# Performance work log

Hardware: AMD Instinct MI355X
Metric: run time of the kernel (lower is better)

## Reference

```python
import jax, jax.numpy as jnp
from jax import lax

D_MODEL = 1024
BATCH = 8
SEQ = 4096
DEPTH = 2
DEC_BATCH = 16
DEC_SEQ = 32
PAST_LEN = 1024

EXPAND = 2
MIX_WIDTH = EXPAND * D_MODEL
N_A_LAYERS = DEPTH // 2
N_B_LAYERS = DEPTH - N_A_LAYERS
RWKV_HEAD = 64
RWKV_HEADS = MIX_WIDTH // RWKV_HEAD
DECAY_RANK = 64
ICLR_RANK = 64
SB_HEAD = 128
SB_HEADS = MIX_WIDTH // SB_HEAD
BLOCK_Q = 128
RMS_EPS = 1e-6
GN_EPS = 64e-5
L2_EPS = 1e-12


def rms_norm(x, g):
    xf = x.astype(jnp.float32)
    y = xf * lax.rsqrt(jnp.mean(xf * xf, axis=-1, keepdims=True) + RMS_EPS)
    return y.astype(x.dtype) * g


def ada_modulate(x, c, g, w_ada, b_ada):
    shift, scale, gate = jnp.split(c @ w_ada + b_ada, 3, axis=-1)
    h = rms_norm(x, g) * (1 + scale[:, None]) + shift[:, None]
    return h, gate[:, None]


def l2_normalize(x):
    xf = x.astype(jnp.float32)
    return (xf * lax.rsqrt(jnp.sum(xf * xf, axis=-1, keepdims=True) + L2_EPS)).astype(x.dtype)


def rwkv7_recurrence(r, decay, k, v, kk, a, s0):
    def step(s, inp):
        r_t, w_t, k_t, v_t, kk_t, a_t = inp
        s_kk = jnp.einsum('bhvk,bhk->bhv', s, kk_t)
        s = (s * w_t[:, :, None, :]
             - s_kk[..., None] * (kk_t * a_t)[:, :, None, :]
             + v_t[..., None] * k_t[:, :, None, :])
        return s, jnp.einsum('bhvk,bhk->bhv', s, r_t)
    xs = tuple(jnp.swapaxes(t.astype(jnp.float32), 0, 1) for t in (r, decay, k, v, kk, a))
    s_fin, ys = lax.scan(step, s0.astype(jnp.float32), xs)
    return jnp.swapaxes(ys, 0, 1).astype(v.dtype), s_fin.astype(s0.dtype)


def rwkv7_layer(x, c, shift_prev, s0, norm_g, ada_w, ada_b, w_in, mu_in, mu_w, mu_a,
                w0, w1, w2, a0, a1, a2, k_k, k_a, r_k, ln_g, ln_b, w_out):
    B, T, _ = x.shape
    h, gate = ada_modulate(x, c, norm_g, ada_w, ada_b)
    h_prev = jnp.concatenate([shift_prev[:, None].astype(h.dtype), h[:, :-1]], axis=1)
    dx = h_prev - h
    w_mu = (w_in.reshape(D_MODEL, 4, MIX_WIDTH) * mu_in.T[:, :, None]).reshape(D_MODEL, 4 * MIX_WIDTH)
    proj = jnp.concatenate([h, dx], axis=-1) @ jnp.concatenate([w_in, w_mu], axis=0)
    r, k, v, z = jnp.split(proj, 4, axis=-1)
    xw = h + dx * mu_w
    xa = h + dx * mu_a
    w_log = -jax.nn.softplus(-(w0 + jnp.tanh(xw @ w1) @ w2)) - 0.5
    decay = jnp.exp(-jnp.exp(w_log.astype(jnp.float32)))
    a = jax.nn.sigmoid(a0 + (xa @ a1) @ a2)
    heads = lambda t: t.reshape(B, T, RWKV_HEADS, RWKV_HEAD)
    r, k, v, a, decay = heads(r), heads(k), heads(v), heads(a), heads(decay)
    kk = l2_normalize(k * k_k.reshape(RWKV_HEADS, RWKV_HEAD))
    k = k * (1 + (a - 1) * k_a.reshape(RWKV_HEADS, RWKV_HEAD))
    y, s_new = rwkv7_recurrence(r, decay, k, v, kk, a, s0)
    yf = y.astype(jnp.float32)
    mean = jnp.mean(yf, axis=-1, keepdims=True)
    var = jnp.mean(jnp.square(yf - mean), axis=-1, keepdims=True)
    y = ((yf - mean) * lax.rsqrt(var + GN_EPS)).astype(y.dtype)
    y = y * ln_g.reshape(RWKV_HEADS, RWKV_HEAD) + ln_b.reshape(RWKV_HEADS, RWKV_HEAD)
    y = y + jnp.sum(r * k * r_k, axis=-1, keepdims=True) * v
    y = y.reshape(B, T, MIX_WIDTH) * jax.nn.silu(z)
    return x + gate * (y @ w_out), h[:, -1], s_new


def head_rms(x, g):
    xf = x.astype(jnp.float32)
    y = xf * lax.rsqrt(jnp.mean(xf * xf, axis=-1, keepdims=True) + RMS_EPS)
    return y.astype(x.dtype) * g


def shared_kv(x_mid, kv_norm_g, kv_w, k_gain):
    B, T, _ = x_mid.shape
    k, v = jnp.split(rms_norm(x_mid, kv_norm_g) @ kv_w, 2, axis=-1)
    k = head_rms(k.reshape(B, T, SB_HEADS, SB_HEAD), k_gain)
    return k, v.reshape(B, T, SB_HEADS, SB_HEAD)


def sb_block(q, k, v, q_start):
    Tq, Tk = q.shape[1], k.shape[1]
    z = jnp.einsum('bqhd,bkhd->bhqk', q, k).astype(jnp.float32) * (SB_HEAD ** -0.5)
    q_pos = q_start + jnp.arange(Tq)
    k_pos = jnp.arange(Tk)
    mask = k_pos[None, :] < q_pos[:, None]
    log_stay = jnp.where(mask, jax.nn.log_sigmoid(-z), 0.0)
    tail = lax.cumsum(log_stay, axis=3, reverse=True) - log_stay
    weights = jnp.where(mask, jnp.exp(jax.nn.log_sigmoid(z) + tail), 0.0)
    return jnp.einsum('bhqk,bkhd->bqhd', weights.astype(v.dtype), v)


def sb_sweep(q, k, v, offset):
    T = q.shape[1]
    outs = []
    for s in range(0, T, BLOCK_Q):
        e = min(s + BLOCK_Q, T)
        outs.append(sb_block(q[:, s:e], k[:, :offset + e], v[:, :offset + e], offset + s))
    return jnp.concatenate(outs, axis=1)


def sb_layer(x, c, k_all, v_all, offset, norm_g, ada_w, ada_b, w_in, q_gain, w_out):
    B, T, _ = x.shape
    h, gate = ada_modulate(x, c, norm_g, ada_w, ada_b)
    q, z = jnp.split(h @ w_in, 2, axis=-1)
    q = head_rms(q.reshape(B, T, SB_HEADS, SB_HEAD), q_gain)
    o = sb_sweep(q, k_all, v_all, offset).reshape(B, T, MIX_WIDTH)
    return x + gate * ((o * jax.nn.silu(z)) @ w_out)


def trunk(x, c, past_k, past_v, shift0, wkv0, p):
    new_shift, new_wkv = [], []
    k_new = v_new = k_all = v_all = None
    offset = 0 if past_k is None else past_k.shape[1]
    for layer in range(DEPTH):
        if layer < N_A_LAYERS:
            i = layer
            x, sh, s = rwkv7_layer(
                x, c, shift0[i], wkv0[i], p['a_norm_g'][i], p['a_ada_w'][i], p['a_ada_b'][i],
                p['a_w_in'][i], p['a_mu_in'][i], p['a_mu_w'][i], p['a_mu_a'][i],
                p['a_w0'][i], p['a_w1'][i], p['a_w2'][i], p['a_a0'][i], p['a_a1'][i], p['a_a2'][i],
                p['a_k_k'][i], p['a_k_a'][i], p['a_r_k'][i], p['a_ln_g'][i], p['a_ln_b'][i],
                p['a_w_out'][i])
            new_shift.append(sh)
            new_wkv.append(s)
            if layer == N_A_LAYERS - 1:
                k_new, v_new = shared_kv(x, p['kv_norm_g'], p['kv_w'], p['k_gain'])
                if past_k is None:
                    k_all, v_all = k_new, v_new
                else:
                    k_all = jnp.concatenate([past_k.astype(k_new.dtype), k_new], axis=1)
                    v_all = jnp.concatenate([past_v.astype(v_new.dtype), v_new], axis=1)
        else:
            j = layer - N_A_LAYERS
            x = sb_layer(x, c, k_all, v_all, offset, p['b_norm_g'][j], p['b_ada_w'][j],
                         p['b_ada_b'][j], p['b_w_in'][j], p['b_q_gain'][j], p['b_w_out'][j])
    return x, k_new, v_new, jnp.stack(new_wkv), jnp.stack(new_shift)


def setup_inputs(seed: int = 0) -> dict:
    key = jax.random.key(seed)
    ks = iter(jax.random.split(key, 48))
    f32 = jnp.float32
    nrm = lambda shape, s: jax.random.normal(next(ks), shape, f32) * s
    uni = lambda shape: jax.random.uniform(next(ks), shape, f32)
    D, E, NA, NB = D_MODEL, MIX_WIDTH, N_A_LAYERS, N_B_LAYERS
    return {
        'x_prompt': nrm((BATCH, SEQ, D), 1.0),
        'x_sample': nrm((DEC_BATCH, DEC_SEQ, D), 1.0),
        'cache_k': nrm((DEC_BATCH, PAST_LEN, SB_HEADS, SB_HEAD), 1.0),
        'cache_v': nrm((DEC_BATCH, PAST_LEN, SB_HEADS, SB_HEAD), 1.0),
        'state_wkv': nrm((NA, DEC_BATCH, RWKV_HEADS, RWKV_HEAD, RWKV_HEAD), RWKV_HEAD ** -0.5),
        'state_shift': nrm((NA, DEC_BATCH, D), 1.0),
        'c_prompt': nrm((BATCH, D), 1.0),
        'c_sample': nrm((DEC_BATCH, D), 1.0),
        'a_norm_g': 1.0 + nrm((NA, D), 0.05),
        'a_ada_w': nrm((NA, D, 3 * D), 0.5 * D ** -0.5),
        'a_ada_b': nrm((NA, 3 * D), 0.01),
        'a_w_in': nrm((NA, D, 4 * E), D ** -0.5),
        'a_mu_in': uni((NA, 4, D)),
        'a_mu_w': uni((NA, D)),
        'a_mu_a': uni((NA, D)),
        'a_w0': nrm((NA, E), 0.5),
        'a_w1': nrm((NA, D, DECAY_RANK), D ** -0.5),
        'a_w2': nrm((NA, DECAY_RANK, E), 0.5 * DECAY_RANK ** -0.5),
        'a_a0': nrm((NA, E), 0.5),
        'a_a1': nrm((NA, D, ICLR_RANK), D ** -0.5),
        'a_a2': nrm((NA, ICLR_RANK, E), 0.5 * ICLR_RANK ** -0.5),
        'a_k_k': 0.85 + nrm((NA, E), 0.05),
        'a_k_a': 1.0 + nrm((NA, E), 0.05),
        'a_r_k': nrm((NA, RWKV_HEADS, RWKV_HEAD), 0.1),
        'a_ln_g': 1.0 + nrm((NA, E), 0.05),
        'a_ln_b': nrm((NA, E), 0.01),
        'a_w_out': nrm((NA, E, D), E ** -0.5),
        'kv_norm_g': 1.0 + nrm((D,), 0.05),
        'kv_w': nrm((D, 2 * E), D ** -0.5),
        'k_gain': 1.0 + nrm((SB_HEAD,), 0.05),
        'b_norm_g': 1.0 + nrm((NB, D), 0.05),
        'b_ada_w': nrm((NB, D, 3 * D), 0.5 * D ** -0.5),
        'b_ada_b': nrm((NB, 3 * D), 0.01),
        'b_w_in': nrm((NB, D, 2 * E), D ** -0.5),
        'b_q_gain': 1.0 + nrm((NB, SB_HEAD), 0.05),
        'b_w_out': nrm((NB, E, D), E ** -0.5),
    }


def reference(x_prompt, x_sample, cache_k, cache_v, state_wkv, state_shift, c_prompt, c_sample,
              a_norm_g, a_ada_w, a_ada_b, a_w_in, a_mu_in, a_mu_w, a_mu_a, a_w0, a_w1, a_w2,
              a_a0, a_a1, a_a2, a_k_k, a_k_a, a_r_k, a_ln_g, a_ln_b, a_w_out,
              kv_norm_g, kv_w, k_gain,
              b_norm_g, b_ada_w, b_ada_b, b_w_in, b_q_gain, b_w_out):
    p = dict(a_norm_g=a_norm_g, a_ada_w=a_ada_w, a_ada_b=a_ada_b, a_w_in=a_w_in, a_mu_in=a_mu_in,
             a_mu_w=a_mu_w, a_mu_a=a_mu_a, a_w0=a_w0, a_w1=a_w1, a_w2=a_w2, a_a0=a_a0,
             a_a1=a_a1, a_a2=a_a2, a_k_k=a_k_k, a_k_a=a_k_a, a_r_k=a_r_k, a_ln_g=a_ln_g,
             a_ln_b=a_ln_b, a_w_out=a_w_out, kv_norm_g=kv_norm_g, kv_w=kv_w, k_gain=k_gain,
             b_norm_g=b_norm_g, b_ada_w=b_ada_w, b_ada_b=b_ada_b, b_w_in=b_w_in,
             b_q_gain=b_q_gain, b_w_out=b_w_out)
    bp = x_prompt.shape[0]
    shift0_p = jnp.zeros((N_A_LAYERS, bp, D_MODEL), x_prompt.dtype)
    wkv0_p = jnp.zeros((N_A_LAYERS, bp, RWKV_HEADS, RWKV_HEAD, RWKV_HEAD), x_prompt.dtype)
    y_prompt, k_prompt, v_prompt, wkv_prompt, shift_prompt = trunk(
        x_prompt, c_prompt, None, None, shift0_p, wkv0_p, p)
    y_sample, k_sample, v_sample, wkv_sample, shift_sample = trunk(
        x_sample, c_sample, cache_k, cache_v, state_shift, state_wkv, p)
    return (y_prompt, y_sample, k_prompt, v_prompt, wkv_prompt, shift_prompt,
            k_sample, v_sample, wkv_sample, shift_sample)
```

## Files before the change

kernel.hip:

```cpp
#include <hip/hip_runtime.h>
#include <hip/hip_cooperative_groups.h>
#include <cstdio>
namespace cg = cooperative_groups;

typedef unsigned short u16;
typedef short bf16x8 __attribute__((ext_vector_type(8)));
typedef short s16x4 __attribute__((ext_vector_type(4)));
typedef float f32x4 __attribute__((ext_vector_type(4)));
typedef float f32x2 __attribute__((ext_vector_type(2)));
typedef __bf16 bf16x2_t __attribute__((ext_vector_type(2)));

#define DEV __device__ __forceinline__

#define NTOK 33280
#define TP 32768
#define NTHREADS 512

#define OFF_Y_P 0
#define OFF_Y_S 33554432
#define OFF_K_P 34078720
#define OFF_V_P 101187584
#define OFF_WKV_P 168296448
#define OFF_SH_P 169345024
#define OFF_K_S 169353216
// ... 48 lines not shown
template <int CTRL>
DEV float dppf(float x) {
  return __int_as_float(__builtin_amdgcn_update_dpp(0, __float_as_int(x), CTRL, 0xf, 0xf, true));
}
DEV float red4(float x) { x += dppf<0xB1>(x); x += dppf<0x4E>(x); return x; }
DEV float red8(float x) { x = red4(x); x += dppf<0x141>(x); return x; }
DEV float red16(float x) { x = red8(x); x += dppf<0x140>(x); return x; }
DEV float wave_sum(float x) {
#pragma unroll
  for (int o = 32; o >= 1; o >>= 1) x += __shfl_xor(x, o);
  return x;
}


#define SCHED_SLOT_OFF 147440
DEV unsigned* sched_ctr(const Params& p, int phase_slot) { return (unsigned*)(p.ws + WS_CTR) + (phase_slot * 8 + (blockIdx.x & 7)) * 16; }
DEV int sched_first(unsigned* ctr, char* smem) {
  int* slot = (int*)(smem + SCHED_SLOT_OFF);
  __syncthreads();
  if (threadIdx.x == 0) *slot = (int)atomicAdd(ctr, 1u);
  __syncthreads();
  return *slot;
}

DEV void group_sync(unsigned* bar, unsigned target) {
  __syncthreads();
  if (threadIdx.x == 0) {
    __hip_atomic_fetch_add(bar, 1u, __ATOMIC_RELAXED, __HIP_MEMORY_SCOPE_AGENT);
    while (__hip_atomic_load(bar, __ATOMIC_RELAXED, __HIP_MEMORY_SCOPE_AGENT) < target) __builtin_amdgcn_s_sleep(2);
  }
  __syncthreads();
// ... 112 lines not shown
#pragma unroll
        for (int i = 0; i < 4; ++i)
#pragma unroll
          for (int j = 0; j < 4; ++j) acc[i][j] = __builtin_amdgcn_mfma_f32_16x16x32_bf16(bfr[j], af[i], acc[i][j], 0, 0, 0);
      }
    }
    if (kt + 1 < nk) G_STORE(st ^ 1, kt + 1);
    __syncthreads();
  }
#undef G_LOAD
#undef G_XFORM
#undef G_STORE
}


#define G2_STAGE_BYTES 65536
template <int AMODE>
DEV void gemm_main256(f32x4 (&acc)[8][4], const u16* __restrict__ A, int lda, const u16* __restrict__ Bt, int ldb, int nk,
                      int m0, int n0, const float* __restrict__ mu, const u16* __restrict__ SH, char* smem) {
  const int tid = threadIdx.x, lane = tid & 63, wid = tid >> 6, wr = wid >> 2, wc = wid & 3, fr = lane & 15, fq = lane >> 4;
  const int lrow = tid >> 3, lch = tid & 7;
#pragma unroll
  for (int i = 0; i < 8; ++i)
#pragma unroll
    for (int j = 0; j < 4; ++j) acc[i][j] = (f32x4){0.f, 0.f, 0.f, 0.f};
  const int arow = 4 * lrow;
  const u16* pa0 = A + (size_t)(m0 + arow) * lda + lch * 8;
  const u16* pp0 = nullptr;
  if (AMODE != 0) pp0 = seq_start(m0 + arow) ? SH + seq_of(m0 + arow) * 1024 + lch * 8 : pa0 - lda;
  const u16* pb0 = Bt + (size_t)(n0 + lrow) * ldb + lch * 8;
  const size_t bstr = (size_t)64 * ldb;
  const int woffB = lrow * 128 + ((lch ^ ((lrow >> 1) & 7)) << 4);
  const int woffA0 = (arow + 0) * 128 + ((lch ^ (((arow + 0) >> 1) & 7)) << 4);
  const int woffA1 = (arow + 1) * 128 + ((lch ^ (((arow + 1) >> 1) & 7)) << 4);
  const int woffA2 = (arow + 2) * 128 + ((lch ^ (((arow + 2) >> 1) & 7)) << 4);
  const int woffA3 = (arow + 3) * 128 + ((lch ^ (((arow + 3) >> 1) & 7)) << 4);
  uint4 ra0, ra1, ra2, ra3, rp0, rb0, rb1, rb2, rb3;
  float4 mu0, mu1;
  rp0 = make_uint4(0, 0, 0, 0);
  mu0 = mu1 = make_float4(0, 0, 0, 0);

#define H_LOAD(kt)                                                                     \
  {                                                                                    \
    const int k0_ = (kt) * 64;                                                         \
    ra0 = *(const uint4*)(pa0 + k0_); ra1 = *(const uint4*)(pa0 + lda + k0_);          \
    ra2 = *(const uint4*)(pa0 + 2 * lda + k0_); ra3 = *(const uint4*)(pa0 + 3 * lda + k0_); \
    if (AMODE == 1) rp0 = *(const uint4*)(pp0 + k0_);                                  \
    rb0 = *(const uint4*)(pb0 + k0_); rb1 = *(const uint4*)(pb0 + bstr + k0_);         \
    rb2 = *(const uint4*)(pb0 + 2 * bstr + k0_); rb3 = *(const uint4*)(pb0 + 3 * bstr + k0_); \
  }
#define H_XFORM(dst, a_, p_)                                                           \
  {                                                                                    \
    if (AMODE == 0) dst = a_;                                                          \
    else {                                                                             \
      float h_[8], q_[8]; unpack8(a_, h_); unpack8(p_, q_);                            \
      dst.x = pack2(h_[0] + mu0.x * (q_[0] - h_[0]), h_[1] + mu0.y * (q_[1] - h_[1])); \
      dst.y = pack2(h_[2] + mu0.z * (q_[2] - h_[2]), h_[3] + mu0.w * (q_[3] - h_[3])); \
      dst.z = pack2(h_[4] + mu1.x * (q_[4] - h_[4]), h_[5] + mu1.y * (q_[5] - h_[5])); \
      dst.w = pack2(h_[6] + mu1.z * (q_[6] - h_[6]), h_[7] + mu1.w * (q_[7] - h_[7])); \
    }                                                                                  \
  }
#define H_STORE(stage, kt)                                                             \
  {                                                                                    \
    char* sA_ = smem + (stage) * G2_STAGE_BYTES; char* sB_ = sA_ + 32768;              \
    uint4 v_;                                                                          \
    if (AMODE == 1) { mu0 = *(const float4*)(muL + (kt) * 64 + lch * 8); mu1 = *(const float4*)(muL + (kt) * 64 + lch * 8 + 4); } \
    H_XFORM(v_, ra0, rp0); *(uint4*)(sA_ + woffA0) = v_;                               \
    H_XFORM(v_, ra1, ra0); *(uint4*)(sA_ + woffA1) = v_;                               \
    H_XFORM(v_, ra2, ra1); *(uint4*)(sA_ + woffA2) = v_;                               \
    H_XFORM(v_, ra3, ra2); *(uint4*)(sA_ + woffA3) = v_;                               \
    *(uint4*)(sB_ + woffB) = rb0; *(uint4*)(sB_ + woffB + 64 * 128) = rb1;             \
    *(uint4*)(sB_ + woffB + 128 * 128) = rb2; *(uint4*)(sB_ + woffB + 192 * 128) = rb3; \
  }
  const float* muL = (const float*)(smem + 2 * G2_STAGE_BYTES);
  if (AMODE == 1) {
    if (tid < 256) *(float4*)(smem + 2 * G2_STAGE_BYTES + tid * 16) = *(const float4*)(mu + tid * 4);
    __syncthreads();
  }
  H_LOAD(0);
  H_STORE(0, 0);
  __syncthreads();
  const int rsw = (fr >> 1) & 7;
  for (int kt = 0; kt < nk; ++kt) {
    const int st = kt & 1;
    if (kt + 1 < nk) H_LOAD(kt + 1);
    __builtin_amdgcn_sched_barrier(0);
    {
      const char* sA = smem + st * G2_STAGE_BYTES;
      const char* sB = sA + 32768;
#pragma unroll
      for (int kk = 0; kk < 2; ++kk) {
        bf16x8 bfr[4];
        const int cho = ((kk * 4 + fq) ^ rsw) << 4;
#pragma unroll
        for (int j = 0; j < 4; ++j) bfr[j] = *(const bf16x8*)(sB + (wc * 64 + j * 16 + fr) * 128 + cho);
#pragma unroll
        for (int i = 0; i < 8; ++i) {
          const bf16x8 af = *(const bf16x8*)(sA + (wr * 128 + i * 16 + fr) * 128 + cho);
#pragma unroll
          for (int j = 0; j < 4; ++j) acc[i][j] = __builtin_amdgcn_mfma_f32_16x16x32_bf16(bfr[j], af, acc[i][j], 0, 0, 0);
        }
      }
    }
    if (kt + 1 < nk) H_STORE(st ^ 1, kt + 1);
    __syncthreads();
  }
#undef H_LOAD
#undef H_XFORM
#undef H_STORE
}

DEV void transpose_tile(const float* __restrict__ src, int N, int k0, int n0, const float* __restrict__ scale, u16* __restrict__ dst,
                        int dstride, int drow0, int dcol0, char* smem) {
  float* tile = (float*)smem;
  const int tid = threadIdx.x;
#pragma unroll
  for (int i = 0; i < 2; ++i) {
    int kl = (tid >> 4) + 32 * i, n4 = (tid & 15) * 4;
    float4 v = *(const float4*)(src + (size_t)(k0 + kl) * N + n0 + n4);
    float s = scale ? scale[k0 + kl] : 1.0f;
    tile[kl * 65 + n4 + 0] = v.x * s; tile[kl * 65 + n4 + 1] = v.y * s;
    tile[kl * 65 + n4 + 2] = v.z * s; tile[kl * 65 + n4 + 3] = v.w * s;
  }
  __syncthreads();
// ... 105 lines not shown
    for (int i = 0; i < 4; ++i) {
      const int c = lane * 4 + 256 * i;
      float4 gg = *(const float4*)(g + c), sh = *(const float4*)(md + c), sc = *(const float4*)(md + 1024 + c);
      float4 h;
      h.x = v[i].x * rstd * gg.x * (1.f + sc.x) + sh.x;
      h.y = v[i].y * rstd * gg.y * (1.f + sc.y) + sh.y;
      h.z = v[i].z * rstd * gg.z * (1.f + sc.z) + sh.z;
      h.w = v[i].w * rstd * gg.w * (1.f + sc.w) + sh.w;
      uint2 o; o.x = pack2(h.x, h.y); o.y = pack2(h.z, h.w);
      *(uint2*)(H0 + (size_t)t * 1024 + c) = o;
      if (last) *(float4*)(so + c) = h;
    }
  }
}

DEV void phase_proj0(const Params& p, char* smem) {
  const int tid = threadIdx.x, lane = tid & 63, wid = tid >> 6, fr = lane & 15, fq = lane >> 4;
  char* ws = p.ws;
  const u16* H0 = (const u16*)(ws + WS_H0);
  const u16* SH = (const u16*)(ws + WS_SH);
  u16* T = (u16*)(ws + WS_T);
  unsigned* ctr = sched_ctr(p, 0);
  const int xcd = blockIdx.x & 7;
  int nxt;
  for (int li = sched_first(ctr, smem); li < 17 + 520; li = sched_commit(nxt, smem)) {
    nxt = sched_prefetch(ctr);
    if (li < 17) {
      const int lmt = xcd + 8 * li;
      if (lmt >= 130) continue;
      const int m0 = lmt * 256;
      {
        const int wr = wid >> 1, wc = wid & 1;
        f32x4 acc[4][4];
        gemm_main<2>(acc, H0, 1024, (const u16*)(ws + WS_L1T), 2048, 32, m0, 0, nullptr, SH, smem);
#pragma unroll
        for (int i = 0; i < 4; ++i)
#pragma unroll
          for (int j = 0; j < 4; ++j) {
            const int m = m0 + wr * 64 + i * 16 + fr, n = wc * 64 + j * 16 + fq * 4;
            f32x4 v = acc[i][j];
            if (wc == 0) { v[0] = tanhf(v[0]); v[1] = tanhf(v[1]); v[2] = tanhf(v[2]); v[3] = tanhf(v[3]); }
            uint2 o; o.x = pack2(v[0], v[1]); o.y = pack2(v[2], v[3]);
            *(uint2*)(T + (size_t)m * 128 + n) = o;
          }
      }
      __threadfence_block();
      __syncthreads();
      {
        const int wr = wid >> 1, wc = wid & 1;
        f32x4 acc[4][4];
        for (int nt = 0; nt < 32; ++nt) {
          const int which = nt >> 4, n0 = (nt & 15) * 128;
          gemm_main<0>(acc, T + which * 64, 128, (const u16*)(ws + (which ? WS_A2T : WS_W2T)), 64, 1, m0, n0, nullptr, nullptr, smem);
          const float* bias = which ? p.in[I_AA0] : p.in[I_AW0];
          u16* dst = (u16*)(ws + (which ? 5ull : 4ull) * SLOT);
          const float sc = which ? 1.0f : -0.60653066f;
#pragma unroll
          for (int i = 0; i < 4; ++i)
#pragma unroll
            for (int j = 0; j < 4; ++j) {
              const int m = m0 + wr * 64 + i * 16 + fr, n = n0 + wc * 64 + j * 16 + fq * 4;
              float4 b4 = *(const float4*)(bias + n);
              f32x4 v = acc[i][j];
              float s0 = sc * sigmoidf_(v[0] + b4.x), s1 = sc * sigmoidf_(v[1] + b4.y), s2 = sc * sigmoidf_(v[2] + b4.z), s3 = sc * sigmoidf_(v[3] + b4.w);
              uint2 o; o.x = pack2(s0, s1); o.y = pack2(s2, s3);
              *(uint2*)(dst + (size_t)m * 2048 + n) = o;
            }
        }
      }
    } else {
      const int wr = wid >> 2, wc = wid & 3;
      f32x4 acc[8][4];
      const int q = li - 17;
      const int mt = q >> 2, nt = 4 * xcd + (q & 3);
      const int part = nt >> 3;
      const int m0 = mt * 256, n0 = nt * 256;
      gemm_main256<1>(acc, H0, 1024, (const u16*)(ws + WS_WT_IN), 1024, 16, m0, n0, p.in[I_AMUIN] + part * 1024, SH, smem);
      u16* dst = (u16*)(ws + (size_t)part * SLOT);
      const int nb = n0 - part * 2048;
#pragma unroll
      for (int i = 0; i < 8; ++i)
#pragma unroll
        for (int j = 0; j < 4; ++j) {
          const int m = m0 + wr * 128 + i * 16 + fr, n = nb + wc * 64 + j * 16 + fq * 4;
          f32x4 v = acc[i][j];
          uint2 o; o.x = pack2(v[0], v[1]); o.y = pack2(v[2], v[3]);
          *(uint2*)(dst + (size_t)m * 2048 + n) = o;
        }
    }
  }
}

DEV void phase_scan(const Params& p, char* smem) {
  const int tid = threadIdx.x, lane = tid & 63, wid = tid >> 6;
  float* Lkk = (float*)smem;
  float* Lw = Lkk + 4096;
  float* Lb = Lw + 4096;
  float* Lk = Lb + 4096;
  float* Lwr = Lk + 4096;
  float* Lv = Lwr + 4096;
  float* LY = Lv + 4096;
  float* Lbon = LY + 4096;
  float* Lsc = Lbon + 64;
  char* ws = p.ws;
  const u16* gR = (const u16*)(ws + 0 * SLOT);
// ... 105 lines not shown
          s0[0] = s0[0] * S##w.x + (S##v.x * S##k.x - d0 * S##b.x);                    \
          s0[1] = s0[1] * S##w.y + (S##v.x * S##k.y - d0 * S##b.y);                    \
          s0[2] = s0[2] * S##w.z + (S##v.x * S##k.z - d0 * S##b.z);                    \
          s0[3] = s0[3] * S##w.w + (S##v.x * S##k.w - d0 * S##b.w);                    \
          s1[0] = s1[0] * S##w.x + (S##v.y * S##k.x - d1 * S##b.x);                    \
          s1[1] = s1[1] * S##w.y + (S##v.y * S##k.y - d1 * S##b.y);                    \
          s1[2] = s1[2] * S##w.z + (S##v.y * S##k.z - d1 * S##b.z);                    \
          s1[3] = s1[3] * S##w.w + (S##v.y * S##k.w - d1 * S##b.w);                    \
          if (kc == 0) *(float2*)(py + (o)) = make_float2(e0 - d0 * S##sc.x + S##v.x * S##sc.y, e1 - d1 * S##sc.x + S##v.y * S##sc.y); \
        }
        float4 Akk, Aw, Ab, Ak, Awr, Bkk, Bw, Bb, Bk, Bwr; float2 Av, Asc, Bv, Bsc;
        SCAN_LD(A, 0);
        for (int t = 0; t < nT; t += 2) {
          SCAN_LD(B, (t + 1) * 64);
          SCAN_STEP(A, t * 64);
          if (t + 2 < nT) { SCAN_LD(A, (t + 2) * 64); }
          SCAN_STEP(B, (t + 1) * 64);
        }
#undef SCAN_LD
#undef SCAN_STEP
      }
      __syncthreads();
      {
        const int tl = c * 64 + tt;
        if (tl < nsteps) {
          float y[8], z[8];
          float4 a = *(const float4*)(LY + tt * 64 + c8), b = *(const float4*)(LY + tt * 64 + c8 + 4);
          y[0] = a.x; y[1] = a.y; y[2] = a.z; y[3] = a.w; y[4] = b.x; y[5] = b.y; y[6] = b.z; y[7] = b.w;
          float sm = y[0] + y[1] + y[2] + y[3] + y[4] + y[5] + y[6] + y[7];
          sm = red8(sm);
          const float mean = sm * (1.f / 64.f);
// ... 21 lines not shown
#undef SCAN_LOAD
    *(float4*)(sout + (2 * rp) * 64 + kc * 4) = make_float4(s0[0], s0[1], s0[2], s0[3]);
    *(float4*)(sout + (2 * rp + 1) * 64 + kc * 4) = make_float4(s1[0], s1[1], s1[2], s1[3]);
  }
}

template <int LAYER>
DEV void phase_outproj(const Params& p, char* smem) {
  const int tid = threadIdx.x, lane = tid & 63, wid = tid >> 6, wr = wid >> 1, wc = wid & 1, fr = lane & 15, fq = lane >> 4;
  char* ws = p.ws;
  const u16* A = (const u16*)(ws + 6 * SLOT);
  const u16* Bt = (const u16*)(ws + (LAYER == 0 ? WS_WT_OUTA : WS_WT_OUTB));
  const float* mod = (const float*)(ws + WS_MOD) + (size_t)LAYER * 24 * 3072;
  float* xmid = (float*)(ws + 0 * SLOT);
  f32x4 acc[4][4];
  unsigned* ctr = sched_ctr(p, LAYER == 0 ? 1 : 3);
  int nxt;
  for (int li = sched_first(ctr, smem); li < 130; li = sched_commit(nxt, smem)) {
    nxt = sched_prefetch(ctr);
    const int item = 130 * (blockIdx.x & 7) + li;
    const int m0 = (item >> 3) * 256, n0 = (item & 7) * 128;
    gemm_main<0>(acc, A, 2048, Bt, 2048, 32, m0, n0, nullptr, nullptr, smem);
#pragma unroll
    for (int i = 0; i < 4; ++i) {
      const int m = m0 + wr * 64 + i * 16 + fr;
      const float* gate = mod + (size_t)seq_of(m) * 3072 + 2048;
#pragma unroll
      for (int j = 0; j < 4; ++j) {
        const int n = n0 + wc * 64 + j * 16 + fq * 4;
        float4 g4 = *(const float4*)(gate + n);
        f32x4 v = acc[i][j];
        if (LAYER == 0) {
          const float* xr = m < TP ? p.in[I_XP] + (size_t)m * 1024 : p.in[I_XS] + (size_t)(m - TP) * 1024;
          float4 x4 = *(const float4*)(xr + n);
          *(float4*)(xmid + (size_t)m * 1024 + n) = make_float4(x4.x + g4.x * v[0], x4.y + g4.y * v[1], x4.z + g4.z * v[2], x4.w + g4.w * v[3]);
        } else {
          float4 x4 = *(const float4*)(xmid + (size_t)m * 1024 + n);
          float* yo = m < TP ? p.out + OFF_Y_P + (size_t)m * 1024 : p.out + OFF_Y_S + (size_t)(m - TP) * 1024;
          *(float4*)(yo + n) = make_float4(x4.x + g4.x * v[0], x4.y + g4.y * v[1], x4.z + g4.z * v[2], x4.w + g4.w * v[3]);
        }
      }
    }
  }
}

DEV void phase_norm1(const Params& p) {
  const int lane = threadIdx.x & 63, wid = threadIdx.x >> 6;
  const float* mod = (const float*)(p.ws + WS_MOD) + (size_t)24 * 3072;
  const float* xmid = (const float*)(p.ws + 0 * SLOT);
  u16* AKV = (u16*)(p.ws + 1 * SLOT);
  u16* AQ = AKV + (size_t)NTOK * 1024;
  const float* gkv = p.in[I_KVNG];
  const float* gb = p.in[I_BNG];
  for (int t = blockIdx.x * 8 + wid; t < NTOK; t += gridDim.x * 8) {
    const float* x = xmid + (size_t)t * 1024;
    const float* md = mod + (size_t)seq_of(t) * 3072;
    float4 v[4];
    float ss = 0.f;
#pragma unroll
// ... 18 lines not shown
  }
}

#define QSCALE (0.08838834764831845f * 1.4426950408889634f)
DEV void phase_proj1(const Params& p, char* smem) {
  const int tid = threadIdx.x, lane = tid & 63, wid = tid >> 6, wr = wid >> 2, wc = wid & 3, fr = lane & 15, fq = lane >> 4;
  char* ws = p.ws;
  const u16* AKV = (const u16*)(ws + 1 * SLOT);
  const u16* AQ = AKV + (size_t)NTOK * 1024;
  u16* KB = (u16*)(ws + 2 * SLOT);
  u16* VB = (u16*)(ws + 3 * SLOT);
  u16* QB = (u16*)(ws + 4 * SLOT);
  u16* ZS = (u16*)(ws + 5 * SLOT);
  f32x4 acc[8][4];
  float* red = (float*)smem;
  unsigned* bar = sched_ctr(p, 2);
  const int gsz = gridDim.x >> 3, gj = blockIdx.x >> 3;
  for (int r = 0; r * gsz < 520; ++r) {
    group_sync(bar, (unsigned)((r + 1) * gsz));
    const int li = r * gsz + gj;
    if (li >= 520) continue;
    const int mt = li >> 2, t = 4 * (blockIdx.x & 7) + (li & 3);
    const int isq = t >> 4, nt = t & 15;
    const int m0 = mt * 256, n0 = nt * 256;
    gemm_main256<0>(acc, isq ? AQ : AKV, 1024, (const u16*)(ws + (isq ? WS_WT_INB : WS_WT_KV)), 1024, 16, m0, n0, nullptr, nullptr, smem);
    if (nt < 8) {
#pragma unroll
      for (int i = 0; i < 8; ++i) {
        float ss = 0.f;
#pragma unroll
        for (int j = 0; j < 4; ++j) ss += acc[i][j][0] * acc[i][j][0] + acc[i][j][1] * acc[i][j][1] + acc[i][j][2] * acc[i][j][2] + acc[i][j][3] * acc[i][j][3];
        red[(wr * 128 + i * 16 + fr) * 16 + wc * 4 + fq] = ss;
      }
      __syncthreads();
      const float* gain = isq ? p.in[I_BQG] : p.in[I_KGAIN];
#pragma unroll
      for (int i = 0; i < 8; ++i) {
// ... 29 lines not shown
          f32x4 v = acc[i][j];
          if (isq) {
            float o0 = v[0] * sigmoidf_(v[0]), o1 = v[1] * sigmoidf_(v[1]), o2 = v[2] * sigmoidf_(v[2]), o3 = v[3] * sigmoidf_(v[3]);
            uint2 o; o.x = pack2(o0, o1); o.y = pack2(o2, o3);
            *(uint2*)(ZS + (size_t)m * 2048 + n) = o;
          } else {
            uint2 o; o.x = pack2(v[0], v[1]); o.y = pack2(v[2], v[3]);
            *(uint2*)(VB + (size_t)m * 2048 + n) = o;
            float* vo = m < TP ? p.out + OFF_V_P + (size_t)m * 2048 : p.out + OFF_V_S + (size_t)(m - TP) * 2048;
            *(float4*)(vo + n) = make_float4(v[0], v[1], v[2], v[3]);
          }
        }
      }
    }
  }
}

DEV unsigned off_b(unsigned row, unsigned ch) { return 256u * row + 16u * (ch ^ (((row & 3) << 2) | ((row >> 2) & 3))); }

DEV void phase_attn(const Params& p, char* smem) {
  const int tid = threadIdx.x, lane = tid & 63, w = tid >> 6, fr = lane & 15, fq = lane >> 4;
  char* ws = p.ws;
  const u16* KB = (const u16*)(ws + 2 * SLOT);
  const u16* VB = (const u16*)(ws + 3 * SLOT);
  const u16* QB = (const u16*)(ws + 4 * SLOT);
  const u16* ZS = (const u16*)(ws + 5 * SLOT);
  u16* OG = (u16*)(ws + 6 * SLOT);
  const int lrow = tid >> 4, lch = tid & 15;
  const unsigned lw0 = off_b(lrow, lch), lw1 = off_b(lrow + 32, lch);
  const int tq = (lane & 15) >> 2, tp = lane & 3;
// ... 154 lines not shown


DEV void grid_barrier(unsigned* bar, unsigned target) {
  __syncthreads();
  if (threadIdx.x == 0) {
    __builtin_amdgcn_fence(__ATOMIC_RELEASE, "agent");
    asm volatile("s_waitcnt vmcnt(0)" ::: "memory");
    __hip_atomic_fetch_add(bar, 1u, __ATOMIC_RELAXED, __HIP_MEMORY_SCOPE_AGENT);
    while (__hip_atomic_load(bar, __ATOMIC_RELAXED, __HIP_MEMORY_SCOPE_AGENT) < target) __builtin_amdgcn_s_sleep(1);
    __builtin_amdgcn_fence(__ATOMIC_ACQUIRE, "agent");
    asm volatile("s_waitcnt vmcnt(0)" ::: "memory");
  }
  __syncthreads();
}

__global__ void __launch_bounds__(NTHREADS) mega(Params p, int lo, int hi) {
  __shared__ __attribute__((aligned(16))) char smem[147456];
  cg::grid_group grid = cg::this_grid();
#ifndef PROBE_DOUBLE
#define PROBE_DOUBLE -1
#endif
#define RUN_PHASE(k, call) if ((k) >= lo && (k) < hi) { if ((k) > lo) { if ((k) == lo + 1) grid.sync(); else grid_barrier((unsigned*)(p.ws + WS_BAR), (unsigned)((k) - lo - 1) * gridDim.x); } call; }
  RUN_PHASE(0, phase_prep(p, smem))
  RUN_PHASE(1, phase_norm0(p))
  RUN_PHASE(2, phase_proj0(p, smem))
  RUN_PHASE(3, phase_scan(p, smem))
  RUN_PHASE(4, phase_outproj<0>(p, smem))
  RUN_PHASE(5, phase_norm1(p))
  RUN_PHASE(6, phase_proj1(p, smem))
  RUN_PHASE(7, phase_attn(p, smem))
  RUN_PHASE(8, phase_outproj<1>(p, smem))
// ... 33 lines not shown
```

Before: 4.629 ms.

## Triple-buffer 256-tile GEMM, add XCC-aware work stealing across phases

```diff
diff --git a/kernel.hip b/kernel.hip
--- a/kernel.hip
+++ b/kernel.hip
@@ -86,7 +86,8 @@
 
 
 #define SCHED_SLOT_OFF 147440
-DEV unsigned* sched_ctr(const Params& p, int phase_slot) { return (unsigned*)(p.ws + WS_CTR) + (phase_slot * 8 + (blockIdx.x & 7)) * 16; }
+DEV int xcc_id() { return (int)(__builtin_amdgcn_s_getreg((3 << 11) | 20) & 0x7u); }
+DEV unsigned* sched_ctr(const Params& p, int phase_slot, int list) { return (unsigned*)(p.ws + WS_CTR) + (phase_slot * 8 + list) * 16; }
 DEV int sched_first(unsigned* ctr, char* smem) {
   int* slot = (int*)(smem + SCHED_SLOT_OFF);
   __syncthreads();
@@ -229,42 +230,41 @@
 }
 
 
-#define G2_STAGE_BYTES 65536
+#define G2_STAGE_BYTES 32768
+#define G2_MU_OFF (3 * G2_STAGE_BYTES)
+DEV int g2_swz(int row) { return (0x78 >> (2 * ((row >> 2) & 3))) & 3; }
 template <int AMODE>
-DEV void gemm_main256(f32x4 (&acc)[8][4], const u16* __restrict__ A, int lda, const u16* __restrict__ Bt, int ldb, int nk,
+DEV void gemm_main256(f32x4 (&acc)[8][4], const u16* __restrict__ A, int lda, const u16* __restrict__ Bt, int ldb, int nk64,
                       int m0, int n0, const float* __restrict__ mu, const u16* __restrict__ SH, char* smem) {
   const int tid = threadIdx.x, lane = tid & 63, wid = tid >> 6, wr = wid >> 2, wc = wid & 3, fr = lane & 15, fq = lane >> 4;
-  const int lrow = tid >> 3, lch = tid & 7;
+  const int nk = nk64 * 2;
+  const int lrow2 = 2 * (tid >> 2), lch = tid & 3;
 #pragma unroll
   for (int i = 0; i < 8; ++i)
 #pragma unroll
     for (int j = 0; j < 4; ++j) acc[i][j] = (f32x4){0.f, 0.f, 0.f, 0.f};
-  const int arow = 4 * lrow;
-  const u16* pa0 = A + (size_t)(m0 + arow) * lda + lch * 8;
+  const u16* pa0 = A + (size_t)(m0 + lrow2) * lda + lch * 8;
   const u16* pp0 = nullptr;
-  if (AMODE != 0) pp0 = seq_start(m0 + arow) ? SH + seq_of(m0 + arow) * 1024 + lch * 8 : pa0 - lda;
-  const u16* pb0 = Bt + (size_t)(n0 + lrow) * ldb + lch * 8;
-  const size_t bstr = (size_t)64 * ldb;
-  const int woffB = lrow * 128 + ((lch ^ ((lrow >> 1) & 7)) << 4);
-  const int woffA0 = (arow + 0) * 128 + ((lch ^ (((arow + 0) >> 1) & 7)) << 4);
-  const int woffA1 = (arow + 1) * 128 + ((lch ^ (((arow + 1) >> 1) & 7)) << 4);
-  const int woffA2 = (arow + 2) * 128 + ((lch ^ (((arow + 2) >> 1) & 7)) << 4);
-  const int woffA3 = (arow + 3) * 128 + ((lch ^ (((arow + 3) >> 1) & 7)) << 4);
-  uint4 ra0, ra1, ra2, ra3, rp0, rb0, rb1, rb2, rb3;
-  float4 mu0, mu1;
-  rp0 = make_uint4(0, 0, 0, 0);
-  mu0 = mu1 = make_float4(0, 0, 0, 0);
-
-#define H_LOAD(kt)                                                                     \
+  if (AMODE != 0) pp0 = seq_start(m0 + lrow2) ? SH + seq_of(m0 + lrow2) * 1024 + lch * 8 : pa0 - lda;
+  const u16* pb0 = Bt + (size_t)(n0 + lrow2) * ldb + lch * 8;
+  const int woff0 = (lrow2 + 0) * 64 + ((lch ^ g2_swz(lrow2 + 0)) << 4);
+  const int woff1 = (lrow2 + 1) * 64 + ((lch ^ g2_swz(lrow2 + 1)) << 4);
+  const float* muL = (const float*)(smem + G2_MU_OFF);
+  if (AMODE == 1) {
+    if (tid < 256) *(float4*)(smem + G2_MU_OFF + tid * 16) = *(const float4*)(mu + tid * 4);
+  }
+  uint4 xa0, xa1, xp, xb0, xb1;
+  uint4 ya0, ya1, yp, yb0, yb1;
+  xp = yp = make_uint4(0, 0, 0, 0);
+
+#define K_LOAD(S, kt)                                                                  \
   {                                                                                    \
-    const int k0_ = (kt) * 64;                                                         \
-    ra0 = *(const uint4*)(pa0 + k0_); ra1 = *(const uint4*)(pa0 + lda + k0_);          \
-    ra2 = *(const uint4*)(pa0 + 2 * lda + k0_); ra3 = *(const uint4*)(pa0 + 3 * lda + k0_); \
-    if (AMODE == 1) rp0 = *(const uint4*)(pp0 + k0_);                                  \
-    rb0 = *(const uint4*)(pb0 + k0_); rb1 = *(const uint4*)(pb0 + bstr + k0_);         \
-    rb2 = *(const uint4*)(pb0 + 2 * bstr + k0_); rb3 = *(const uint4*)(pb0 + 3 * bstr + k0_); \
-  }
-#define H_XFORM(dst, a_, p_)                                                           \
+    const int k0_ = (kt) * 32;                                                         \
+    S##a0 = *(const uint4*)(pa0 + k0_); S##a1 = *(const uint4*)(pa0 + lda + k0_);      \
+    if (AMODE == 1) S##p = *(const uint4*)(pp0 + k0_);                                 \
+    S##b0 = *(const uint4*)(pb0 + k0_); S##b1 = *(const uint4*)(pb0 + ldb + k0_);      \
+  }
+#define K_XFORM(dst, a_, p_)                                                           \
   {                                                                                    \
     if (AMODE == 0) dst = a_;                                                          \
     else {                                                                             \
@@ -275,54 +275,60 @@
       dst.w = pack2(h_[6] + mu1.z * (q_[6] - h_[6]), h_[7] + mu1.w * (q_[7] - h_[7])); \
     }                                                                                  \
   }
-#define H_STORE(stage, kt)                                                             \
+#define K_STORE(S, stage, kt)                                                          \
   {                                                                                    \
-    char* sA_ = smem + (stage) * G2_STAGE_BYTES; char* sB_ = sA_ + 32768;              \
-    uint4 v_;                                                                          \
-    if (AMODE == 1) { mu0 = *(const float4*)(muL + (kt) * 64 + lch * 8); mu1 = *(const float4*)(muL + (kt) * 64 + lch * 8 + 4); } \
-    H_XFORM(v_, ra0, rp0); *(uint4*)(sA_ + woffA0) = v_;                               \
-    H_XFORM(v_, ra1, ra0); *(uint4*)(sA_ + woffA1) = v_;                               \
-    H_XFORM(v_, ra2, ra1); *(uint4*)(sA_ + woffA2) = v_;                               \
-    H_XFORM(v_, ra3, ra2); *(uint4*)(sA_ + woffA3) = v_;                               \
-    *(uint4*)(sB_ + woffB) = rb0; *(uint4*)(sB_ + woffB + 64 * 128) = rb1;             \
-    *(uint4*)(sB_ + woffB + 128 * 128) = rb2; *(uint4*)(sB_ + woffB + 192 * 128) = rb3; \
-  }
-  const float* muL = (const float*)(smem + 2 * G2_STAGE_BYTES);
-  if (AMODE == 1) {
-    if (tid < 256) *(float4*)(smem + 2 * G2_STAGE_BYTES + tid * 16) = *(const float4*)(mu + tid * 4);
-    __syncthreads();
-  }
-  H_LOAD(0);
-  H_STORE(0, 0);
+    char* sA_ = smem + (stage) * G2_STAGE_BYTES; char* sB_ = sA_ + 16384;              \
+    uint4 v_; float4 mu0, mu1;                                                         \
+    if (AMODE == 1) { mu0 = *(const float4*)(muL + (kt) * 32 + lch * 8); mu1 = *(const float4*)(muL + (kt) * 32 + lch * 8 + 4); } \
+    K_XFORM(v_, S##a0, S##p); *(uint4*)(sA_ + woff0) = v_;                             \
+    K_XFORM(v_, S##a1, S##a0); *(uint4*)(sA_ + woff1) = v_;                            \
+    *(uint4*)(sB_ + woff0) = S##b0; *(uint4*)(sB_ + woff1) = S##b1;                    \
+  }
+#define K_COMPUTE_HALF(stage, i0)                                                      \
+  {                                                                                    \
+    const char* sA_ = smem + (stage) * G2_STAGE_BYTES;                                 \
+    _Pragma("unroll") for (int i = (i0); i < (i0) + 4; ++i) {                          \
+      const bf16x8 af = *(const bf16x8*)(sA_ + (wr * 128 + i * 16 + fr) * 64 + cho);   \
+      _Pragma("unroll") for (int j = 0; j < 4; ++j) acc[i][j] = __builtin_amdgcn_mfma_f32_16x16x32_bf16(bfr[j], af, acc[i][j], 0, 0, 0); \
+    }                                                                                  \
+  }
+#define K_LOAD_B(stage)                                                                \
+  {                                                                                    \
+    const char* sB_ = smem + (stage) * G2_STAGE_BYTES + 16384;                         \
+    _Pragma("unroll") for (int j = 0; j < 4; ++j) bfr[j] = *(const bf16x8*)(sB_ + (wc * 64 + j * 16 + fr) * 64 + cho); \
+  }
+#define K_ITER(kt, L, S)                                                               \
+  {                                                                                    \
+    K_LOAD(L, min((kt) + 2, nk - 1));                                                  \
+    __builtin_amdgcn_sched_barrier(0);                                                 \
+    bf16x8 bfr[4];                                                                     \
+    K_LOAD_B(cu);                                                                      \
+    K_COMPUTE_HALF(cu, 0);                                                             \
+    __builtin_amdgcn_sched_barrier(0);                                                 \
+    K_STORE(S, nx, min((kt) + 1, nk - 1));                                             \
+    __builtin_amdgcn_sched_barrier(0);                                                 \
+    if (AMODE == 1) K_LOAD_B(cu);                                                      \
+    K_COMPUTE_HALF(cu, 4);                                                             \
+    __syncthreads();                                                                   \
+    cu = nx; nx = (nx == 2) ? 0 : nx + 1;                                              \
+  }
+  const int cho = (fq ^ g2_swz(fr)) << 4;
+  if (AMODE == 1) __syncthreads();
+  K_LOAD(x, 0);
+  K_LOAD(y, 1);
+  K_STORE(x, 0, 0);
   __syncthreads();
-  const int rsw = (fr >> 1) & 7;
-  for (int kt = 0; kt < nk; ++kt) {
-    const int st = kt & 1;
-    if (kt + 1 < nk) H_LOAD(kt + 1);
-    __builtin_amdgcn_sched_barrier(0);
-    {
-      const char* sA = smem + st * G2_STAGE_BYTES;
-      const char* sB = sA + 32768;
-#pragma unroll
-      for (int kk = 0; kk < 2; ++kk) {
-        bf16x8 bfr[4];
-        const int cho = ((kk * 4 + fq) ^ rsw) << 4;
-#pragma unroll
-        for (int j = 0; j < 4; ++j) bfr[j] = *(const bf16x8*)(sB + (wc * 64 + j * 16 + fr) * 128 + cho);
-#pragma unroll
-        for (int i = 0; i < 8; ++i) {
-          const bf16x8 af = *(const bf16x8*)(sA + (wr * 128 + i * 16 + fr) * 128 + cho);
-#pragma unroll
-          for (int j = 0; j < 4; ++j) acc[i][j] = __builtin_amdgcn_mfma_f32_16x16x32_bf16(bfr[j], af, acc[i][j], 0, 0, 0);
-        }
-      }
-    }
-    if (kt + 1 < nk) H_STORE(st ^ 1, kt + 1);
-    __syncthreads();
-  }
-#undef H_LOAD
-#undef H_XFORM
-#undef H_STORE
+  int cu = 0, nx = 1;
+  for (int kt = 0; kt < nk; kt += 2) {
+    K_ITER(kt, x, y);
+    K_ITER(kt + 1, y, x);
+  }
+#undef K_LOAD
+#undef K_XFORM
+#undef K_STORE
+#undef K_COMPUTE_HALF
+#undef K_LOAD_B
+#undef K_ITER
 }
 
 DEV void transpose_tile(const float* __restrict__ src, int N, int k0, int n0, const float* __restrict__ scale, u16* __restrict__ dst,
@@ -458,81 +464,95 @@
   }
 }
 
-DEV void phase_proj0(const Params& p, char* smem) {
+DEV void phase_proj0_lora(const Params& p, char* smem) {
   const int tid = threadIdx.x, lane = tid & 63, wid = tid >> 6, fr = lane & 15, fq = lane >> 4;
+  const int wr = wid >> 1, wc = wid & 1;
   char* ws = p.ws;
   const u16* H0 = (const u16*)(ws + WS_H0);
   const u16* SH = (const u16*)(ws + WS_SH);
   u16* T = (u16*)(ws + WS_T);
-  unsigned* ctr = sched_ctr(p, 0);
-  const int xcd = blockIdx.x & 7;
+  const int xcc0 = xcc_id();
   int nxt;
-  for (int li = sched_first(ctr, smem); li < 17 + 520; li = sched_commit(nxt, smem)) {
+  f32x4 acc[4][4];
+  for (int ls = 0; ls < 8; ++ls) {
+  const int xcd = (xcc0 + ls) & 7;
+  unsigned* ctr = sched_ctr(p, 0, xcd);
+  for (int li = sched_first(ctr, smem); li < 17; li = sched_commit(nxt, smem)) {
     nxt = sched_prefetch(ctr);
-    if (li < 17) {
-      const int lmt = xcd + 8 * li;
-      if (lmt >= 130) continue;
-      const int m0 = lmt * 256;
-      {
-        const int wr = wid >> 1, wc = wid & 1;
-        f32x4 acc[4][4];
-        gemm_main<2>(acc, H0, 1024, (const u16*)(ws + WS_L1T), 2048, 32, m0, 0, nullptr, SH, smem);
-#pragma unroll
-        for (int i = 0; i < 4; ++i)
-#pragma unroll
-          for (int j = 0; j < 4; ++j) {
-            const int m = m0 + wr * 64 + i * 16 + fr, n = wc * 64 + j * 16 + fq * 4;
-            f32x4 v = acc[i][j];
-            if (wc == 0) { v[0] = tanhf(v[0]); v[1] = tanhf(v[1]); v[2] = tanhf(v[2]); v[3] = tanhf(v[3]); }
-            uint2 o; o.x = pack2(v[0], v[1]); o.y = pack2(v[2], v[3]);
-            *(uint2*)(T + (size_t)m * 128 + n) = o;
-          }
-      }
-      __threadfence_block();
-      __syncthreads();
-      {
-        const int wr = wid >> 1, wc = wid & 1;
-        f32x4 acc[4][4];
-        for (int nt = 0; nt < 32; ++nt) {
-          const int which = nt >> 4, n0 = (nt & 15) * 128;
-          gemm_main<0>(acc, T + which * 64, 128, (const u16*)(ws + (which ? WS_A2T : WS_W2T)), 64, 1, m0, n0, nullptr, nullptr, smem);
-          const float* bias = which ? p.in[I_AA0] : p.in[I_AW0];
-          u16* dst = (u16*)(ws + (which ? 5ull : 4ull) * SLOT);
-          const float sc = which ? 1.0f : -0.60653066f;
-#pragma unroll
-          for (int i = 0; i < 4; ++i)
-#pragma unroll
-            for (int j = 0; j < 4; ++j) {
-              const int m = m0 + wr * 64 + i * 16 + fr, n = n0 + wc * 64 + j * 16 + fq * 4;
-              float4 b4 = *(const float4*)(bias + n);
-              f32x4 v = acc[i][j];
-              float s0 = sc * sigmoidf_(v[0] + b4.x), s1 = sc * sigmoidf_(v[1] + b4.y), s2 = sc * sigmoidf_(v[2] + b4.z), s3 = sc * sigmoidf_(v[3] + b4.w);
-              uint2 o; o.x = pack2(s0, s1); o.y = pack2(s2, s3);
-              *(uint2*)(dst + (size_t)m * 2048 + n) = o;
-            }
-        }
-      }
-    } else {
-      const int wr = wid >> 2, wc = wid & 3;
-      f32x4 acc[8][4];
-      const int q = li - 17;
-      const int mt = q >> 2, nt = 4 * xcd + (q & 3);
-      const int part = nt >> 3;
-      const int m0 = mt * 256, n0 = nt * 256;
-      gemm_main256<1>(acc, H0, 1024, (const u16*)(ws + WS_WT_IN), 1024, 16, m0, n0, p.in[I_AMUIN] + part * 1024, SH, smem);
-      u16* dst = (u16*)(ws + (size_t)part * SLOT);
-      const int nb = n0 - part * 2048;
-#pragma unroll
-      for (int i = 0; i < 8; ++i)
+    const int lmt = xcd + 8 * li;
+    if (lmt >= 130) continue;
+    const int m0 = lmt * 256;
+    gemm_main<2>(acc, H0, 1024, (const u16*)(ws + WS_L1T), 2048, 32, m0, 0, nullptr, SH, smem);
+#pragma unroll
+    for (int i = 0; i < 4; ++i)
+#pragma unroll
+      for (int j = 0; j < 4; ++j) {
+        const int m = m0 + wr * 64 + i * 16 + fr, n = wc * 64 + j * 16 + fq * 4;
+        f32x4 v = acc[i][j];
+        if (wc == 0) { v[0] = tanhf(v[0]); v[1] = tanhf(v[1]); v[2] = tanhf(v[2]); v[3] = tanhf(v[3]); }
+        uint2 o; o.x = pack2(v[0], v[1]); o.y = pack2(v[2], v[3]);
+        *(uint2*)(T + (size_t)m * 128 + n) = o;
+      }
+    __threadfence_block();
+    __syncthreads();
+    for (int nt = 0; nt < 32; ++nt) {
+      const int which = nt >> 4, n0 = (nt & 15) * 128;
+      gemm_main<0>(acc, T + which * 64, 128, (const u16*)(ws + (which ? WS_A2T : WS_W2T)), 64, 1, m0, n0, nullptr, nullptr, smem);
+      const float* bias = which ? p.in[I_AA0] : p.in[I_AW0];
+      u16* dst = (u16*)(ws + (which ? 5ull : 4ull) * SLOT);
+      const float sc = which ? 1.0f : -0.60653066f;
+#pragma unroll
+      for (int i = 0; i < 4; ++i)
 #pragma unroll
         for (int j = 0; j < 4; ++j) {
-          const int m = m0 + wr * 128 + i * 16 + fr, n = nb + wc * 64 + j * 16 + fq * 4;
+          const int m = m0 + wr * 64 + i * 16 + fr, n = n0 + wc * 64 + j * 16 + fq * 4;
+          float4 b4 = *(const float4*)(bias + n);
           f32x4 v = acc[i][j];
-          uint2 o; o.x = pack2(v[0], v[1]); o.y = pack2(v[2], v[3]);
+          float s0 = sc * sigmoidf_(v[0] + b4.x), s1 = sc * sigmoidf_(v[1] + b4.y), s2 = sc * sigmoidf_(v[2] + b4.z), s3 = sc * sigmoidf_(v[3] + b4.w);
+          uint2 o; o.x = pack2(s0, s1); o.y = pack2(s2, s3);
           *(uint2*)(dst + (size_t)m * 2048 + n) = o;
         }
     }
   }
+  }
+}
+
+DEV void phase_proj0_main(const Params& p, char* smem) {
+  const int tid = threadIdx.x, lane = tid & 63, wid = tid >> 6, fr = lane & 15, fq = lane >> 4;
+  const int wr = wid >> 2, wc = wid & 3;
+  char* ws = p.ws;
+  const u16* H0 = (const u16*)(ws + WS_H0);
+  const u16* SH = (const u16*)(ws + WS_SH);
+  const int xcc0 = xcc_id();
+  int nxt;
+  f32x4 acc[8][4];
+  for (int ls = 0; ls < 8; ++ls) {
+  const int xcd = (xcc0 + ls) & 7;
+  unsigned* ctr = sched_ctr(p, 4, xcd);
+  for (int q = sched_first(ctr, smem); q < 520; q = sched_commit(nxt, smem)) {
+    nxt = sched_prefetch(ctr);
+    const int mt = q >> 2, nt = 4 * xcd + (q & 3);
+    const int part = nt >> 3;
+    const int m0 = mt * 256, n0 = nt * 256;
+    gemm_main256<1>(acc, H0, 1024, (const u16*)(ws + WS_WT_IN), 1024, 16, m0, n0, p.in[I_AMUIN] + part * 1024, SH, smem);
+    u16* dst = (u16*)(ws + (size_t)part * SLOT);
+    const int nb = n0 - part * 2048;
+#pragma unroll
+    for (int i = 0; i < 8; ++i)
+#pragma unroll
+      for (int j = 0; j < 4; ++j) {
+        const int m = m0 + wr * 128 + i * 16 + fr, n = nb + wc * 64 + j * 16 + fq * 4;
+        f32x4 v = acc[i][j];
+        uint2 o; o.x = pack2(v[0], v[1]); o.y = pack2(v[2], v[3]);
+        *(uint2*)(dst + (size_t)m * 2048 + n) = o;
+      }
+  }
+  }
+}
+
+DEV void phase_proj0(const Params& p, char* smem) {
+  phase_proj0_lora(p, smem);
+  phase_proj0_main(p, smem);
 }
 
 DEV void phase_scan(const Params& p, char* smem) {
@@ -668,7 +688,7 @@
         for (int t = 0; t < nT; t += 2) {
           SCAN_LD(B, (t + 1) * 64);
           SCAN_STEP(A, t * 64);
-          if (t + 2 < nT) { SCAN_LD(A, (t + 2) * 64); }
+          SCAN_LD(A, (t + 2) * 64);
           SCAN_STEP(B, (t + 1) * 64);
         }
 #undef SCAN_LD
@@ -720,11 +740,14 @@
   const float* mod = (const float*)(ws + WS_MOD) + (size_t)LAYER * 24 * 3072;
   float* xmid = (float*)(ws + 0 * SLOT);
   f32x4 acc[4][4];
-  unsigned* ctr = sched_ctr(p, LAYER == 0 ? 1 : 3);
+  const int xcc0 = xcc_id();
   int nxt;
+  for (int ls = 0; ls < 8; ++ls) {
+  const int xcd = (xcc0 + ls) & 7;
+  unsigned* ctr = sched_ctr(p, LAYER == 0 ? 1 : 3, xcd);
   for (int li = sched_first(ctr, smem); li < 130; li = sched_commit(nxt, smem)) {
     nxt = sched_prefetch(ctr);
-    const int item = 130 * (blockIdx.x & 7) + li;
+    const int item = 130 * xcd + li;
     const int m0 = (item >> 3) * 256, n0 = (item & 7) * 128;
     gemm_main<0>(acc, A, 2048, Bt, 2048, 32, m0, n0, nullptr, nullptr, smem);
 #pragma unroll
@@ -749,6 +772,7 @@
     }
   }
 }
+}
 
 DEV void phase_norm1(const Params& p) {
   const int lane = threadIdx.x & 63, wid = threadIdx.x >> 6;
@@ -797,13 +821,14 @@
   u16* ZS = (u16*)(ws + 5 * SLOT);
   f32x4 acc[8][4];
   float* red = (float*)smem;
-  unsigned* bar = sched_ctr(p, 2);
-  const int gsz = gridDim.x >> 3, gj = blockIdx.x >> 3;
-  for (int r = 0; r * gsz < 520; ++r) {
-    group_sync(bar, (unsigned)((r + 1) * gsz));
-    const int li = r * gsz + gj;
-    if (li >= 520) continue;
-    const int mt = li >> 2, t = 4 * (blockIdx.x & 7) + (li & 3);
+  const int xcc0 = xcc_id();
+  int nxt;
+  for (int ls = 0; ls < 8; ++ls) {
+  const int xcd = (xcc0 + ls) & 7;
+  unsigned* ctr = sched_ctr(p, 2, xcd);
+  for (int li = sched_first(ctr, smem); li < 520; li = sched_commit(nxt, smem)) {
+    nxt = sched_prefetch(ctr);
+    const int mt = li >> 2, t = 4 * xcd + (li & 3);
     const int isq = t >> 4, nt = t & 15;
     const int m0 = mt * 256, n0 = nt * 256;
     gemm_main256<0>(acc, isq ? AQ : AKV, 1024, (const u16*)(ws + (isq ? WS_WT_INB : WS_WT_KV)), 1024, 16, m0, n0, nullptr, nullptr, smem);
@@ -863,6 +888,7 @@
       }
     }
   }
+}
 }
 
 DEV unsigned off_b(unsigned row, unsigned ch) { return 256u * row + 16u * (ch ^ (((row & 3) << 2) | ((row >> 2) & 3))); }
@@ -1047,7 +1073,7 @@
   __syncthreads();
 }
 
-__global__ void __launch_bounds__(NTHREADS) mega(Params p, int lo, int hi) {
+__global__ void __launch_bounds__(NTHREADS) __attribute__((target("no-packed-fp32-ops"))) mega(Params p, int lo, int hi) {
   __shared__ __attribute__((aligned(16))) char smem[147456];
   cg::grid_group grid = cg::this_grid();
 #ifndef PROBE_DOUBLE
```

Result: faster. 4.442 ms (-4.0%).
